# Kernel tuning notes

Measured on AMD Instinct MI355X. Metric: run time of the kernel, lower is better.

## Reference

```python
"""Bidirectional hybrid encoder trunk: DEPTH interleaved layers.

Even layers use 2-D neighbourhood attention over the (ROWS x GRID_W) token grid.
Odd layers use a multi-scale centred pooling mixer (PoolFormer style).
Every layer is followed by a SwiGLU FFN and a gated per-layer input embedding
(Gemma-3n style). Pre-RMSNorm, plain residual adds, one final RMSNorm.

Inputs:  x (BATCH, SEQ, D_MODEL) float32, p (DEPTH, BATCH, SEQ, PLE_DIM) float32,
         plus per-layer parameters.
Output:  (BATCH, SEQ, D_MODEL)
"""
import jax, jax.numpy as jnp
from jax import lax

D_MODEL = 2048
BATCH = 4
SEQ = 2048
DEPTH = 4

GRID_W = 64
N_HEADS = 64
HEAD_DIM = D_MODEL // N_HEADS
WIN_H = 8
WIN_W = 16
POOL_WINDOWS = (2, 4, 8, 16)
N_GROUPS = len(POOL_WINDOWS)
GROUP_CH = D_MODEL // N_GROUPS
D_FF = ((8 * D_MODEL + 3 * 256 - 1) // (3 * 256)) * 256
PLE_DIM = 256
N_MIXERS = 2
N_ATTN = (DEPTH + 1) // 2
N_POOL = DEPTH // 2
RMS_EPS = 1e-6


def rms_norm(x, g):
    xf = x.astype(jnp.float32)
    y = xf * lax.rsqrt(jnp.mean(xf * xf, axis=-1, keepdims=True) + RMS_EPS)
    return (y * g.astype(jnp.float32)).astype(x.dtype)


def neighbourhood_attention(h, w_qkv, b_qkv, w_o, rpb):
    """2-D neighbourhood attention; h (B, S, D), rpb (H, 2*WIN_H-1, 2*WIN_W-1)."""
    B, S, _ = h.shape
    rows = S // GRID_W
    kh = min(WIN_H, rows)
    qkv = (h @ w_qkv + b_qkv).reshape(B, S, 3, N_HEADS, HEAD_DIM)
    q = qkv[:, :, 0] * (HEAD_DIM ** -0.5)
    k = qkv[:, :, 1]
    v = qkv[:, :, 2]

    qc = jnp.arange(GRID_W)[:, None]
    kc = jnp.arange(GRID_W)[None, :]
    c_start = jnp.clip(qc - WIN_W // 2, 0, GRID_W - WIN_W)
    col_mask = (kc >= c_start) & (kc < c_start + WIN_W)
    dc_idx = jnp.clip(kc - qc, -(WIN_W - 1), WIN_W - 1) + (WIN_W - 1)
    mask = jnp.broadcast_to(col_mask[:, None, :], (GRID_W, kh, GRID_W)).reshape(GRID_W, kh * GRID_W)
    neg = jnp.finfo(jnp.float32).min

    def row_block(r):
        r_start = jnp.clip(r - kh // 2, 0, rows - kh)
        qb = lax.dynamic_slice_in_dim(q, r * GRID_W, GRID_W, axis=1)
        kb = lax.dynamic_slice_in_dim(k, r_start * GRID_W, kh * GRID_W, axis=1)
        vb = lax.dynamic_slice_in_dim(v, r_start * GRID_W, kh * GRID_W, axis=1)
        dr_idx = r_start + jnp.arange(kh) - r + (WIN_H - 1)
        bias = rpb[:, dr_idx[None, :, None], dc_idx[:, None, :]]
        bias = bias.reshape(N_HEADS, GRID_W, kh * GRID_W).astype(jnp.float32)
        s = jnp.einsum('bqhd,bkhd->bhqk', qb, kb).astype(jnp.float32) + bias[None]
        s = jnp.where(mask[None, None], s, neg)
        pr = jax.nn.softmax(s, axis=-1).astype(vb.dtype)
        return jnp.einsum('bhqk,bkhd->bqhd', pr, vb)

    o = lax.map(row_block, jnp.arange(rows))
    o = jnp.transpose(o, (1, 0, 2, 3, 4)).reshape(B, S, N_HEADS * HEAD_DIM)
    return o @ w_o


def multiscale_pool(h, w_pool, scale):
    """Centred mean pooling (windows 2/4/8/16 per channel group) minus identity,
    per-group linear map, per-channel scale. h (B, S, D)."""
    B, S, D = h.shape
    hf = h.astype(jnp.float32)
    csum = jnp.concatenate([jnp.zeros((B, 1, D), jnp.float32), lax.cumsum(hf, axis=1)], axis=1)
    csum = csum.reshape(B, S + 1, N_GROUPS, GROUP_CH)
    t = jnp.arange(S)
    means = []
    for g, w in enumerate(POOL_WINDOWS):
        lo = jnp.clip(t - w // 2, 0, S)
        hi = jnp.clip(t + w - w // 2, 0, S)
        cnt = (hi - lo).astype(jnp.float32)
        cg = csum[:, :, g]
        seg = jnp.take(cg, hi, axis=1) - jnp.take(cg, lo, axis=1)
        means.append(seg / cnt[None, :, None])
    pooled = jnp.stack(means, axis=2)
    mixed = (pooled - hf.reshape(B, S, N_GROUPS, GROUP_CH)).astype(h.dtype)
    out = jnp.einsum('bsgc,gce->bsge', mixed, w_pool).reshape(B, S, D)
    return out * scale


def swiglu(h, w_gate, w_up, w_down):
    return (jax.nn.silu(h @ w_gate) * (h @ w_up)) @ w_down


def setup_inputs(seed: int = 0) -> dict:
    key = jax.random.key(seed)
    ks = jax.random.split(key, 24)
    f32 = jnp.float32
    nrm = lambda k, shape, s: jax.random.normal(k, shape, f32) * s
    gain = lambda k, shape: 1.0 + 0.01 * jax.random.normal(k, shape, f32)
    return {
        "x": nrm(ks[0], (BATCH, SEQ, D_MODEL), 1.0),
        "p": nrm(ks[1], (DEPTH, BATCH, SEQ, PLE_DIM), 1.0),
        "attn_norm_g": gain(ks[2], (N_ATTN, D_MODEL)),
        "w_qkv": nrm(ks[3], (N_ATTN, D_MODEL, 3 * D_MODEL), D_MODEL ** -0.5),
        "b_qkv": nrm(ks[4], (N_ATTN, 3 * D_MODEL), 0.01),
        "w_o": nrm(ks[5], (N_ATTN, D_MODEL, D_MODEL), D_MODEL ** -0.5),
        "rpb": nrm(ks[6], (N_ATTN, N_HEADS, 2 * WIN_H - 1, 2 * WIN_W - 1), 0.1),
        "pool_norm_g": gain(ks[7], (N_POOL, D_MODEL)),
        "w_pool": nrm(ks[8], (N_POOL, N_GROUPS, GROUP_CH, GROUP_CH), GROUP_CH ** -0.5),
        "pool_scale": 1.0 + 0.1 * jax.random.normal(ks[9], (N_POOL, D_MODEL), f32),
        "ffn_norm_g": gain(ks[10], (DEPTH, D_MODEL)),
        "w_gate": nrm(ks[11], (DEPTH, D_MODEL, D_FF), D_MODEL ** -0.5),
        "w_up": nrm(ks[12], (DEPTH, D_MODEL, D_FF), D_MODEL ** -0.5),
        "w_down": nrm(ks[13], (DEPTH, D_FF, D_MODEL), D_FF ** -0.5),
        "ple_norm_g": gain(ks[14], (DEPTH, D_MODEL)),
        "w_ple_gate": nrm(ks[15], (DEPTH, D_MODEL, D_MODEL), D_MODEL ** -0.5),
        "b_ple_gate": nrm(ks[16], (DEPTH, D_MODEL), 0.01),
        "w_ple_proj": nrm(ks[17], (DEPTH, PLE_DIM, D_MODEL), PLE_DIM ** -0.5),
        "final_norm_g": gain(ks[18], (D_MODEL,)),
    }


def reference(x, p, attn_norm_g, w_qkv, b_qkv, w_o, rpb, pool_norm_g, w_pool, pool_scale,
              ffn_norm_g, w_gate, w_up, w_down, ple_norm_g, w_ple_gate, b_ple_gate,
              w_ple_proj, final_norm_g):
    for i in range(DEPTH):
        j = i // N_MIXERS
        if i % N_MIXERS == 0:
            x = x + neighbourhood_attention(rms_norm(x, attn_norm_g[j]), w_qkv[j], b_qkv[j], w_o[j], rpb[j])
        else:
            x = x + multiscale_pool(rms_norm(x, pool_norm_g[j]), w_pool[j], pool_scale[j])
        x = x + swiglu(rms_norm(x, ffn_norm_g[i]), w_gate[i], w_up[i], w_down[i])
        gate = jax.nn.sigmoid(rms_norm(x, ple_norm_g[i]) @ w_ple_gate[i] + b_ple_gate[i])
        x = x + (p[i] @ w_ple_proj[i]) * gate
    return rms_norm(x, final_norm_g)
```

## Files before the change

kernel.hip:

```cpp
#include <hip/hip_runtime.h>
#include <hip/hip_cooperative_groups.h>
#include <cstdio>
#include <cstdint>
namespace cg = cooperative_groups;

#define LAS __attribute__((address_space(3)))
typedef unsigned short bf16_t;
typedef short bf16x8 __attribute__((ext_vector_type(8)));
typedef float f32x4 __attribute__((ext_vector_type(4)));
typedef unsigned u32x4 __attribute__((ext_vector_type(4)));
typedef unsigned u32x2 __attribute__((ext_vector_type(2)));

constexpr int D = 2048, NTOK = 8192, SEQ = 2048, DFF = 5632, PLE = 256, NH = 64, HD = 32, DEPTH = 4;
constexpr float RMS_EPS = 1e-6f;
constexpr float LOG2E = 1.4426950408889634f;
constexpr float QSCALE = 0.17677669529663687f * LOG2E;

constexpr size_t MiB = 1u << 20;
constexpr size_t WS_WQK = 0;
constexpr size_t WS_WV = WS_WQK + 32 * MiB;
constexpr size_t WS_WO = WS_WV + 16 * MiB;
constexpr size_t WS_WPOOL = WS_WO + 16 * MiB;
constexpr size_t WS_WGU = WS_WPOOL + 4 * MiB;
constexpr size_t WS_WD = WS_WGU + 176 * MiB;
constexpr size_t WS_WPG = WS_WD + 88 * MiB;
constexpr size_t WS_WPP = WS_WPG + 32 * MiB;
constexpr size_t WS_PB = WS_WPP + 4 * MiB;
constexpr size_t WS_X = WS_PB + 16 * MiB;
constexpr size_t WS_H = WS_X + 64 * MiB;
constexpr size_t WS_QK = WS_H + 32 * MiB;
constexpr size_t WS_VT = WS_QK + 64 * MiB;
constexpr size_t WS_ACT = WS_QK;
constexpr size_t WS_O = WS_VT + 32 * MiB;
constexpr size_t WS_PP = WS_O + 32 * MiB;
constexpr size_t WS_SSQ = WS_PP + 32 * MiB;
constexpr size_t WS_H2 = WS_SSQ + 1 * MiB;
constexpr size_t WS_END = WS_H2 + 32 * MiB;

constexpr int NWAVES = 8;
constexpr int LDS_BYTES = 147456;

namespace pg8 {
constexpr int BM = 256, BK = 64, HALF = 128, HTB = HALF * BK * 2, NXCD = 8, WGM = 8;

__host__ __device__ __forceinline__ int lds_byte(int r, int c) { const int st = (r >> 4) * 2 + (c >> 5), rr = r & 15, cc = c & 31, ob = rr * 64 + cc * 2; return st * 1024 + (ob ^ (((ob >> 9) & 1) << 5)); }
__host__ __device__ __forceinline__ void stage_rc(int b, int& R, int& C) { const int st = b / 1024, sb = b % 1024, swz = sb ^ (((sb >> 9) & 1) << 5); R = (st >> 1) * 16 + swz / 64; C = (st & 1) * 32 + (swz % 64) / 2; }
__host__ __device__ __forceinline__ int perm32(int rho) { const int n = rho >> 4, i = rho & 15; return 8 * (i >> 2) + 4 * n + (i & 3); }

struct Unit { int pm, pn; };
struct Gemm { const bf16_t* A; const bf16_t* Bt; int M, N, K, lda, agrp_shift, agrp_cols; };

struct StaticOrder {
    int nM, nN, nwg, G, c;
    __device__ void init(int M, int N, int G_, int c_) { asm volatile("" : "+s"(c_)); nM = M / BM; nN = N / BM; nwg = nM * nN; G = G_; c = c_; }
    __device__ bool next(int i, Unit& u) const {
        const long L = (long)i * G + c; if (L >= nwg) return false;
        int wgid = (int)L; { const int q = nwg / NXCD, r = nwg % NXCD, xcd = wgid % NXCD, off = wgid / NXCD; wgid = (xcd < r ? xcd * (q + 1) : r * (q + 1) + (xcd - r) * q) + off; }
        const int nig = WGM * nN, gid = wgid / nig, fm = gid * WGM, gsz = (nM - fm) < WGM ? (nM - fm) : WGM;
        u.pm = fm + ((wgid % nig) % gsz); u.pn = (wgid % nig) / gsz; return true;
    }
};

__device__ __forceinline__ unsigned cvt_pk_bf16(float lo, float hi) { unsigned r; asm("v_cvt_pk_bf16_f32 %0, %1, %2" : "=v"(r) : "v"(lo), "v"(hi)); return r; }
__device__ __forceinline__ float bf_lo(unsigned w) { return __builtin_bit_cast(float, w << 16); }
__device__ __forceinline__ float bf_hi(unsigned w) { return __builtin_bit_cast(float, w & 0xffff0000u); }

typedef f32x4 Acc[2][2][4][2];

__device__ __forceinline__ float rms_r(float ssq) { return 1.f / sqrtf(ssq * (1.f / D) + RMS_EPS); }
__device__ __forceinline__ void ssq_add(float* p, float v) { __hip_atomic_fetch_add(p, v, __ATOMIC_RELAXED, __HIP_MEMORY_SCOPE_AGENT); }

struct EpiBf16 {
    bf16_t* O; int ldc; const float* bias; const float* ssq; int nscale_tiles; float bscale;
    __device__ __forceinline__ void operator()(const Acc& acc, const Unit& u, int wr, int wc, int fr, int fq) const {
        const int row0 = u.pm * BM + wr * 64 + fr, col0 = u.pn * BM + wc * 32 + 8 * fq;
        const float bs = (u.pn < nscale_tiles) ? bscale : 1.f;
        f32x4 bv[2][2];
#pragma unroll
        for (int bj = 0; bj < 2; ++bj)
#pragma unroll
            for (int n = 0; n < 2; ++n) bv[bj][n] = bias ? *(const f32x4*)(bias + col0 + bj * HALF + 4 * n) * bs : (f32x4){0.f, 0.f, 0.f, 0.f};
#pragma unroll
        for (int ai = 0; ai < 2; ++ai)
#pragma unroll
            for (int m = 0; m < 4; ++m) {
                const int row = row0 + ai * HALF + m * 16;
                const float rr = ssq ? rms_r(ssq[row]) : 1.f;
                bf16_t* rowp = O + (size_t)row * ldc + col0;
#pragma unroll
                for (int bj = 0; bj < 2; ++bj) {
                    const f32x4 v0 = acc[ai][bj][m][0] * rr + bv[bj][0], v1 = acc[ai][bj][m][1] * rr + bv[bj][1];
                    u32x4 w; w.x = cvt_pk_bf16(v0[0], v0[1]); w.y = cvt_pk_bf16(v0[2], v0[3]); w.z = cvt_pk_bf16(v1[0], v1[1]); w.w = cvt_pk_bf16(v1[2], v1[3]);
                    *(u32x4*)(rowp + bj * HALF) = w;
                }
            }
    }
};

struct EpiVT {
    bf16_t* O; const float* bias; const float* ssq;
    __device__ __forceinline__ void operator()(const Acc& acc, const Unit& u, int wr, int wc, int fr, int fq) const {
        const int row0 = u.pm * BM + wr * 64 + fr, col0 = u.pn * BM + wc * 32 + 8 * fq;
        f32x4 rv[2][2];
#pragma unroll
        for (int bj = 0; bj < 2; ++bj)
#pragma unroll
            for (int n = 0; n < 2; ++n) { const f32x4 s = *(const f32x4*)(ssq + col0 + bj * HALF + 4 * n); rv[bj][n] = (f32x4){rms_r(s[0]), rms_r(s[1]), rms_r(s[2]), rms_r(s[3])}; }
#pragma unroll
        for (int ai = 0; ai < 2; ++ai)
#pragma unroll
            for (int m = 0; m < 4; ++m) {
                const int row = row0 + ai * HALF + m * 16;
                const float br = bias[row];
                bf16_t* rowp = O + (size_t)row * NTOK + col0;
#pragma unroll
                for (int bj = 0; bj < 2; ++bj) {
                    const f32x4 v0 = acc[ai][bj][m][0] * rv[bj][0] + br, v1 = acc[ai][bj][m][1] * rv[bj][1] + br;
                    u32x4 w; w.x = cvt_pk_bf16(v0[0], v0[1]); w.y = cvt_pk_bf16(v0[2], v0[3]); w.z = cvt_pk_bf16(v1[0], v1[1]); w.w = cvt_pk_bf16(v1[2], v1[3]);
                    *(u32x4*)(rowp + bj * HALF) = w;
                }
            }
    }
};

struct EpiResid {
    const float* xin; float* xout; bf16_t* xb; float* ssq_out;
    __device__ __forceinline__ void operator()(const Acc& acc, const Unit& u, int wr, int wc, int fr, int fq) const {
        const int row0 = u.pm * BM + wr * 64 + fr, col0 = u.pn * BM + wc * 32 + 8 * fq;
#pragma unroll
        for (int ai = 0; ai < 2; ++ai)
#pragma unroll
            for (int m = 0; m < 4; ++m) {
                const int row = row0 + ai * HALF + m * 16;
                const size_t off = (size_t)row * D + col0;
                float ss = 0.f;
#pragma unroll
                for (int bj = 0; bj < 2; ++bj) {
                    const f32x4 x0 = *(const f32x4*)(xin + off + bj * HALF) + acc[ai][bj][m][0], x1 = *(const f32x4*)(xin + off + bj * HALF + 4) + acc[ai][bj][m][1];
                    *(f32x4*)(xout + off + bj * HALF) = x0; *(f32x4*)(xout + off + bj * HALF + 4) = x1;
                    u32x4 w; w.x = cvt_pk_bf16(x0[0], x0[1]); w.y = cvt_pk_bf16(x0[2], x0[3]); w.z = cvt_pk_bf16(x1[0], x1[1]); w.w = cvt_pk_bf16(x1[2], x1[3]);
                    *(u32x4*)(xb + off + bj * HALF) = w;
                    ss += (x0[0] * x0[0] + x0[1] * x0[1]) + (x0[2] * x0[2] + x0[3] * x0[3]) + (x1[0] * x1[0] + x1[1] * x1[1]) + (x1[2] * x1[2] + x1[3] * x1[3]);
                }
                ss += __shfl_xor(ss, 16); ss += __shfl_xor(ss, 32);
                if (fq == 0) ssq_add(ssq_out + row, ss);
            }
    }
};

struct EpiGU {
    bf16_t* O; const float* ssq;
    __device__ __forceinline__ void operator()(const Acc& acc, const Unit& u, int wr, int wc, int fr, int fq) const {
        const int row0 = u.pm * BM + wr * 64 + fr, col0 = u.pn * HALF + wc * 32 + 8 * fq;
#pragma unroll
        for (int ai = 0; ai < 2; ++ai)
#pragma unroll
            for (int m = 0; m < 4; ++m) {
                const int row = row0 + ai * HALF + m * 16;
                const float rr = rms_r(ssq[row]);
                float r[8];
#pragma unroll
                for (int n = 0; n < 2; ++n)
#pragma unroll
                    for (int j = 0; j < 4; ++j) {
                        const float g = acc[ai][0][m][n][j] * rr, up = acc[ai][1][m][n][j] * rr;
                        r[n * 4 + j] = g * __builtin_amdgcn_rcpf(1.f + __builtin_amdgcn_exp2f(-g * LOG2E)) * up;
                    }
                u32x4 w; w.x = cvt_pk_bf16(r[0], r[1]); w.y = cvt_pk_bf16(r[2], r[3]); w.z = cvt_pk_bf16(r[4], r[5]); w.w = cvt_pk_bf16(r[6], r[7]);
                *(u32x4*)(O + (size_t)row * DFF + col0) = w;
            }
    }
};

struct EpiPle {
    float* x; bf16_t* xb; const bf16_t* pp; const float* bias; const float* ssq_in; float* ssq_out;
    __device__ __forceinline__ void operator()(const Acc& acc, const Unit& u, int wr, int wc, int fr, int fq) const {
        const int row0 = u.pm * BM + wr * 64 + fr, col0 = u.pn * BM + wc * 32 + 8 * fq;
        f32x4 bv[2][2];
#pragma unroll
        for (int bj = 0; bj < 2; ++bj)
#pragma unroll
            for (int n = 0; n < 2; ++n) bv[bj][n] = *(const f32x4*)(bias + col0 + bj * HALF + 4 * n);
#pragma unroll
        for (int ai = 0; ai < 2; ++ai)
#pragma unroll
            for (int m = 0; m < 4; ++m) {
                const int row = row0 + ai * HALF + m * 16;
                const size_t off = (size_t)row * D + col0;
                const float rr = rms_r(ssq_in[row]);
                float ss = 0.f;
#pragma unroll
                for (int bj = 0; bj < 2; ++bj) {
                    const u32x4 pw = *(const u32x4*)(pp + off + bj * HALF);
                    const f32x4 p0 = {bf_lo(pw.x), bf_hi(pw.x), bf_lo(pw.y), bf_hi(pw.y)}, p1 = {bf_lo(pw.z), bf_hi(pw.z), bf_lo(pw.w), bf_hi(pw.w)};
                    f32x4 x0 = *(const f32x4*)(x + off + bj * HALF), x1 = *(const f32x4*)(x + off + bj * HALF + 4);
                    const f32x4 a0 = acc[ai][bj][m][0] * rr + bv[bj][0], a1 = acc[ai][bj][m][1] * rr + bv[bj][1];
#pragma unroll
                    for (int j = 0; j < 4; ++j) {
                        x0[j] += p0[j] * __builtin_amdgcn_rcpf(1.f + __builtin_amdgcn_exp2f(-a0[j] * LOG2E));
                        x1[j] += p1[j] * __builtin_amdgcn_rcpf(1.f + __builtin_amdgcn_exp2f(-a1[j] * LOG2E));
                    }
                    *(f32x4*)(x + off + bj * HALF) = x0; *(f32x4*)(x + off + bj * HALF + 4) = x1;
                    u32x4 w; w.x = cvt_pk_bf16(x0[0], x0[1]); w.y = cvt_pk_bf16(x0[2], x0[3]); w.z = cvt_pk_bf16(x1[0], x1[1]); w.w = cvt_pk_bf16(x1[2], x1[3]);
                    *(u32x4*)(xb + off + bj * HALF) = w;
                    ss += (x0[0] * x0[0] + x0[1] * x0[1]) + (x0[2] * x0[2] + x0[3] * x0[3]) + (x1[0] * x1[0] + x1[1] * x1[1]) + (x1[2] * x1[2] + x1[3] * x1[3]);
                }
                ss += __shfl_xor(ss, 16); ss += __shfl_xor(ss, 32);
                if (fq == 0) ssq_add(ssq_out + row, ss);
            }
    }
};

template <class Epi>
__device__ __forceinline__ void gemm_phase(LAS unsigned char* lds, const Gemm g, const StaticOrder& S, const Epi& E) {
    int tid = threadIdx.x; asm volatile("" : "+v"(tid));
    const int wid = __builtin_amdgcn_readfirstlane(tid >> 6), lane = tid & 63, wr = wid >> 2, wc = wid & 3, fr = lane & 15, fq = lane >> 4;
    const int K = g.K, nt = K / BK, lda = g.lda;
    unsigned voffA[2], voffB[2];
#pragma unroll
    for (int i = 0; i < 2; ++i) { int R, C; stage_rc(tid * 16 + i * 8192, R, C); const int Rb = (R & ~31) + perm32(R & 31);
        voffA[i] = (unsigned)(R * lda + C) * 2u; voffB[i] = (unsigned)(Rb * K + C) * 2u; }
    const size_t kstep = (size_t)(BK * 2);
    const size_t hstepA = (size_t)HALF * lda * 2, hstepB = (size_t)HALF * K * 2;
    const size_t tstepA = 2 * hstepA, tstepB = 2 * hstepB;
    const unsigned ldsw = (unsigned)wid * 1024u;
    const int aoff = lds_byte(wr * 64 + fr, fq * 8), boff = lds_byte(wc * 32 + fr, fq * 8);
#define PG8_SA(b, h) (((b) * 2 + (h)) * HTB)
#define PG8_SB(b, h) ((4 + (b) * 2 + (h)) * HTB)
#define PG8_STAGE(bufoff, gbase, voff) do { _Pragma("unroll") for (int _i = 0; _i < 2; ++_i) \
        __builtin_amdgcn_global_load_lds((const unsigned*)((const char*)(gbase) + (voff)[_i]), (LAS unsigned*)(lds + (bufoff) + ldsw + _i * 8192), 16, 0, 0); } while (0)
#define PG8_LDA(dst, b, h) do { _Pragma("unroll") for (int m = 0; m < 4; ++m) _Pragma("unroll") for (int k = 0; k < 2; ++k) dst[m][k] = *(const LAS bf16x8*)(lds + PG8_SA(b, h) + aoff + m * 2048 + k * 1024); } while (0)
#define PG8_LDB(dst, b, h) do { _Pragma("unroll") for (int n = 0; n < 2; ++n) _Pragma("unroll") for (int k = 0; k < 2; ++k) dst[n][k] = *(const LAS bf16x8*)(lds + PG8_SB(b, h) + boff + n * 2048 + k * 1024); } while (0)
#define PG8_MMA(ai, bj, At, Bt) do { __builtin_amdgcn_s_setprio(1); _Pragma("unroll") for (int m = 0; m < 4; ++m) _Pragma("unroll") for (int n = 0; n < 2; ++n) _Pragma("unroll") for (int k = 0; k < 2; ++k) \
        acc[ai][bj][m][n] = __builtin_amdgcn_mfma_f32_16x16x32_bf16(Bt[n][k], At[m][k], acc[ai][bj][m][n], 0, 0, 0); __builtin_amdgcn_s_setprio(0); } while (0)
#define PG8_WAIT_V(n) asm volatile("s_waitcnt vmcnt(" #n ")" ::: "memory")
#define PG8_WAIT_L(n) asm volatile("s_waitcnt lgkmcnt(" #n ")" ::: "memory")
#define PG8_BAR __builtin_amdgcn_s_barrier()
#define PG8_SCHED __builtin_amdgcn_sched_barrier(0)
#define PG8_AOFF(u) ((size_t)(u).pm * tstepA + (size_t)(((u).pn >> g.agrp_shift) * g.agrp_cols) * 2)
    Unit cur, nxt; int ui = 0;
    if (!S.next(0, cur)) return;
    f32x4 acc[2][2][4][2];
#pragma unroll
    for (int a = 0; a < 2; ++a)
#pragma unroll
        for (int b = 0; b < 2; ++b)
#pragma unroll
            for (int m = 0; m < 4; ++m)
#pragma unroll
                for (int n = 0; n < 2; ++n) acc[a][b][m][n] = (f32x4){0.f, 0.f, 0.f, 0.f};
    bf16x8 At[4][2], B0[2][2], B1[2][2];
    const char* cA = (const char*)g.A + PG8_AOFF(cur); const char* cB = (const char*)g.Bt + (size_t)cur.pn * tstepB;
    PG8_STAGE(PG8_SB(0, 0), cB, voffB); PG8_STAGE(PG8_SB(0, 1), cB + hstepB, voffB); PG8_STAGE(PG8_SA(0, 0), cA, voffA); PG8_STAGE(PG8_SA(0, 1), cA + hstepA, voffA);
    if (wr == 1) PG8_BAR;
    PG8_WAIT_V(2); PG8_BAR;
    PG8_STAGE(PG8_SB(1, 0), cB + kstep, voffB); PG8_STAGE(PG8_SA(1, 0), cA + kstep, voffA); PG8_STAGE(PG8_SB(1, 1), cB + hstepB + kstep, voffB);
    PG8_WAIT_V(6); PG8_BAR;
    for (;;) {
        const bool has_next = S.next(ui + 1, nxt);
        const char* nA = has_next ? (const char*)g.A + PG8_AOFF(nxt) : cA; const char* nB = has_next ? (const char*)g.Bt + (size_t)nxt.pn * tstepB : cB;
        for (int t = 0; t < nt; t += 2) {
            const bool last = (t == nt - 2);
            const char* a1 = cA + (size_t)(t + 1) * kstep;
            const char* a2 = last ? nA : cA + (size_t)(t + 2) * kstep; const char* b2 = last ? nB : cB + (size_t)(t + 2) * kstep;
            const char* a3 = a2 + kstep; const char* b3 = b2 + kstep;
            PG8_LDB(B0, 0, 0); PG8_LDB(B1, 0, 1); PG8_SCHED; PG8_LDA(At, 0, 0); PG8_STAGE(PG8_SA(1, 1), a1 + hstepA, voffA);
            PG8_WAIT_V(8); PG8_WAIT_L(0); PG8_BAR; PG8_MMA(0, 0, At, B0); PG8_MMA(0, 1, At, B1); PG8_BAR; PG8_SCHED;
            PG8_LDA(At, 0, 1); PG8_STAGE(PG8_SB(0, 0), b2, voffB); PG8_STAGE(PG8_SB(0, 1), b2 + hstepB, voffB); PG8_STAGE(PG8_SA(0, 0), a2, voffA);
            PG8_WAIT_V(8); PG8_WAIT_L(0); PG8_BAR; PG8_MMA(1, 0, At, B0); PG8_MMA(1, 1, At, B1); PG8_BAR; PG8_SCHED;
            PG8_LDB(B0, 1, 0); PG8_LDB(B1, 1, 1); PG8_SCHED; PG8_LDA(At, 1, 0); PG8_STAGE(PG8_SA(0, 1), a2 + hstepA, voffA);
            PG8_WAIT_V(8); PG8_WAIT_L(0); PG8_BAR; PG8_MMA(0, 0, At, B0); PG8_MMA(0, 1, At, B1); PG8_BAR; PG8_SCHED;
            PG8_LDA(At, 1, 1); PG8_STAGE(PG8_SB(1, 0), b3, voffB); PG8_STAGE(PG8_SB(1, 1), b3 + hstepB, voffB); PG8_STAGE(PG8_SA(1, 0), a3, voffA);
            PG8_WAIT_V(8); PG8_WAIT_L(0); PG8_BAR; PG8_MMA(1, 0, At, B0); PG8_MMA(1, 1, At, B1); PG8_BAR; PG8_SCHED;
        }
        if (wr == 0) PG8_BAR;
        E(acc, cur, wr, wc, fr, fq);
        if (!has_next) break;
#pragma unroll
        for (int a = 0; a < 2; ++a)
#pragma unroll
            for (int b = 0; b < 2; ++b)
#pragma unroll
                for (int m = 0; m < 4; ++m)
#pragma unroll
                    for (int n = 0; n < 2; ++n) acc[a][b][m][n] = (f32x4){0.f, 0.f, 0.f, 0.f};
        cur = nxt; cA = nA; cB = nB; ++ui;
        if (wr == 1) PG8_BAR;
    }
    PG8_WAIT_V(0);
    PG8_BAR;
#undef PG8_SA
#undef PG8_SB
#undef PG8_STAGE
#undef PG8_LDA
#undef PG8_LDB
#undef PG8_MMA
#undef PG8_WAIT_V
#undef PG8_WAIT_L
#undef PG8_BAR
#undef PG8_SCHED
#undef PG8_AOFF
}
}

using pg8::cvt_pk_bf16;

__device__ __forceinline__ float wave_sum(float v) {
#pragma unroll
    for (int o = 1; o < 64; o <<= 1) v += __shfl_xor(v, o);
    return v;
}

__device__ __forceinline__ void conv_item(const float* __restrict__ W, int N, bf16_t* __restrict__ WT, int ldk, int mode, int row_off, int n_lo, int nblk,
                                          const float* __restrict__ sn, const float* __restrict__ gk, float sc, LAS float* scr, int item, int lane) {
    const int kb = item / nblk, nb = item % nblk, k0 = 64 * kb, n0 = n_lo + 32 * nb;
    const float s = sc * (sn ? sn[n0 + (lane & 31)] : 1.f);
    const float* wp = W + (size_t)(k0 + (lane >> 5)) * N + n0 + (lane & 31);
    float v[32];
#pragma unroll
    for (int i = 0; i < 32; ++i) v[i] = __builtin_nontemporal_load(wp + (size_t)(2 * i) * N);
#pragma unroll
    for (int i = 0; i < 32; ++i) scr[(2 * i + (lane >> 5)) * 33 + (lane & 31)] = v[i] * s;
    asm volatile("s_waitcnt lgkmcnt(0)" ::: "memory");
    const int c = lane & 7;
    f32x4 g0 = {1.f, 1.f, 1.f, 1.f}, g1 = g0;
    if (gk) { g0 = *(const f32x4*)(gk + k0 + 8 * c); g1 = *(const f32x4*)(gk + k0 + 8 * c + 4); }
    const int nn0 = n0 - n_lo;
    const int drow0 = (mode == 0) ? row_off + nn0 : 256 * (nn0 >> 7) + 128 * (mode - 1) + (nn0 & 127);
#pragma unroll
    for (int j = 0; j < 4; ++j) { const int n = (lane >> 3) + 8 * j; const LAS float* sp = scr + (8 * c) * 33 + n;
        u32x4 o; o.x = cvt_pk_bf16(sp[0 * 33] * g0[0], sp[1 * 33] * g0[1]); o.y = cvt_pk_bf16(sp[2 * 33] * g0[2], sp[3 * 33] * g0[3]);
        o.z = cvt_pk_bf16(sp[4 * 33] * g1[0], sp[5 * 33] * g1[1]); o.w = cvt_pk_bf16(sp[6 * 33] * g1[2], sp[7 * 33] * g1[3]);
        *(u32x4*)(WT + (size_t)(drow0 + n) * ldk + k0 + 8 * c) = o; }
    asm volatile("s_waitcnt lgkmcnt(0)" ::: "memory");
}
__device__ __forceinline__ void conv_mat(const float* W, int K, int N, bf16_t* WT, int mode, int row_off, int n_lo, int n_hi, const float* sn, const float* gk, float sc,
                                         LAS float* scr, int& rot, int gw, int NGW, int lane) {
    const int nblk = (n_hi - n_lo) >> 5, nitems = (K >> 6) * nblk;
    int it = gw - rot; if (it < 0) it += NGW;
    for (; it < nitems; it += NGW) conv_item(W, N, WT, K, mode, row_off, n_lo, nblk, sn, gk, sc, scr, it, lane);
    rot = (rot + nitems) % NGW;
}

__device__ __forceinline__ void xb_ssq_phase(const float* __restrict__ x, bf16_t* __restrict__ xb, float* __restrict__ ssq, int gw, int NGW, int lane) {
    for (int m = gw; m < NTOK; m += NGW) {
        const f32x4* xr = (const f32x4*)(x + (size_t)m * D) + lane;
        f32x4 v[8]; float s = 0.f;
#pragma unroll
        for (int j = 0; j < 8; ++j) { v[j] = xr[64 * j]; s += (v[j].x * v[j].x + v[j].y * v[j].y) + (v[j].z * v[j].z + v[j].w * v[j].w); }
        s = wave_sum(s);
        u32x2* o8 = (u32x2*)(xb + (size_t)m * D) + lane;
#pragma unroll
        for (int j = 0; j < 8; ++j) { u32x2 w; w.x = cvt_pk_bf16(v[j].x, v[j].y); w.y = cvt_pk_bf16(v[j].z, v[j].w); o8[64 * j] = w; }
        if (lane == 0) ssq[m] = s;
    }
}
__device__ __forceinline__ void final_norm_phase(const float* __restrict__ x, const float* __restrict__ ssq, const float* __restrict__ g, float* __restrict__ out, int gtid, int nthr) {
    for (int idx = gtid; idx < NTOK * (D / 4); idx += nthr) {
        const int row = idx >> 9, c4 = idx & 511;
        const float r = pg8::rms_r(ssq[row]);
        ((f32x4*)out)[idx] = ((const f32x4*)x)[idx] * r * ((const f32x4*)g)[c4];
    }
}

__device__ __forceinline__ void poolmix_phase(const bf16_t* __restrict__ XB, const float* __restrict__ ssq, const float* __restrict__ g, bf16_t* __restrict__ MX, int gtid, int nthr) {
    for (int idx = gtid; idx < NTOK * (D / 8); idx += nthr) {
        const int tg = idx >> 8, ch = (idx & 255) * 8, grp = ch >> 9, w = 2 << grp;
        const int t = tg & (SEQ - 1);
        const int lo = max(t - (w >> 1), 0), hi = min(t + w - (w >> 1), SEQ);
        float a[8];
#pragma unroll
        for (int e = 0; e < 8; ++e) a[e] = 0.f;
        const bf16_t* base = XB + (size_t)(tg - t) * D + ch;
        const float* sb = ssq + (tg - t);
        for (int tt = lo; tt < hi; ++tt) {
            const u32x4 v = *(const u32x4*)(base + (size_t)tt * D);
            const float r = pg8::rms_r(sb[tt]);
            a[0] += pg8::bf_lo(v.x) * r; a[1] += pg8::bf_hi(v.x) * r; a[2] += pg8::bf_lo(v.y) * r; a[3] += pg8::bf_hi(v.y) * r;
            a[4] += pg8::bf_lo(v.z) * r; a[5] += pg8::bf_hi(v.z) * r; a[6] += pg8::bf_lo(v.w) * r; a[7] += pg8::bf_hi(v.w) * r;
        }
        const float inv = 1.f / (float)(hi - lo), rs = pg8::rms_r(sb[t]);
        const u32x4 sv = *(const u32x4*)(base + (size_t)t * D);
        const f32x4 g0 = *(const f32x4*)(g + ch), g1 = *(const f32x4*)(g + ch + 4);
        u32x4 o;
        o.x = cvt_pk_bf16((a[0] * inv - pg8::bf_lo(sv.x) * rs) * g0[0], (a[1] * inv - pg8::bf_hi(sv.x) * rs) * g0[1]);
        o.y = cvt_pk_bf16((a[2] * inv - pg8::bf_lo(sv.y) * rs) * g0[2], (a[3] * inv - pg8::bf_hi(sv.y) * rs) * g0[3]);
        o.z = cvt_pk_bf16((a[4] * inv - pg8::bf_lo(sv.z) * rs) * g1[0], (a[5] * inv - pg8::bf_hi(sv.z) * rs) * g1[1]);
        o.w = cvt_pk_bf16((a[6] * inv - pg8::bf_lo(sv.w) * rs) * g1[2], (a[7] * inv - pg8::bf_hi(sv.w) * rs) * g1[3]);
        *(u32x4*)(MX + (size_t)tg * D + ch) = o;
    }
}

__device__ __forceinline__ f32x4 mfma16(bf16x8 a, bf16x8 b, f32x4 c) { return __builtin_amdgcn_mfma_f32_16x16x32_bf16(a, b, c, 0, 0, 0); }

constexpr int AT_K = 0, AT_V = 61440, AT_B = 122880, AT_BCOPY = 3840 + 64;

__device__ __forceinline__ void attn_qblock(const bf16_t* __restrict__ QK, bf16_t* __restrict__ O, LAS unsigned char* lds,
                                            size_t tok0, int r, int r_start, int il0, int j, int h, int ql, int fq) {
    const int cs = (j == 0) ? 0 : (j == 1) ? 8 : (j == 2) ? 24 : 32;
    const int qc = 16 * j + ql;
    const int c_start = min(max(qc - 8, 0), 48);
    const size_t qtok = tok0 + (size_t)r * 64 + qc;
    const bf16x8 qf = *(const bf16x8*)(QK + qtok * 4096 + h * 32 + fq * 8);
    const int t = cs + 8 * (ql >> 2) + (ql & 3);
    const LAS unsigned char* kp = lds + AT_K + (il0 * 64 + t) * 64 + ((fq ^ ((t >> 3) & 3)) * 16);
    const int x0 = cs + 8 * fq - qc + 31;
    const LAS unsigned char* bp = lds + AT_B + (x0 & 3) * AT_BCOPY + ((r_start - r + 7) * 64 + (x0 & ~3)) * 4;
    const LAS unsigned char* vp = lds + AT_V + (il0 * 32 + ql) * 128 + ((((cs >> 3) + fq) ^ ((ql >> 1) & 7)) * 16);
    const int kc0 = cs + 8 * fq - c_start;
    f32x4 sx[8], sy[8];
#pragma unroll
    for (int i = 0; i < 8; ++i) {
        const bf16x8 kx = *(const LAS bf16x8*)(kp + i * 4096), ky = *(const LAS bf16x8*)(kp + i * 4096 + 256);
        const f32x4 z = {0.f, 0.f, 0.f, 0.f};
        sx[i] = mfma16(kx, qf, z); sy[i] = mfma16(ky, qf, z);
    }
    float mx = -INFINITY;
#pragma unroll
    for (int i = 0; i < 8; ++i) {
        const f32x4 b0 = *(const LAS f32x4*)(bp + i * 256), b1 = *(const LAS f32x4*)(bp + i * 256 + 16);
#pragma unroll
        for (int e = 0; e < 4; ++e) {
            const float v = ((unsigned)(kc0 + e) < 16u) ? sx[i][e] + b0[e] : -INFINITY;
            const float w = ((unsigned)(kc0 + e + 4) < 16u) ? sy[i][e] + b1[e] : -INFINITY;
            sx[i][e] = v; sy[i][e] = w; mx = fmaxf(mx, fmaxf(v, w));
        }
    }
    mx = fmaxf(mx, __shfl_xor(mx, 16)); mx = fmaxf(mx, __shfl_xor(mx, 32));
    float l = 0.f;
    f32x4 o0 = {0.f, 0.f, 0.f, 0.f}, o1 = {0.f, 0.f, 0.f, 0.f};
#pragma unroll
    for (int i = 0; i < 8; ++i) {
        float p[8];
#pragma unroll
        for (int e = 0; e < 4; ++e) { p[e] = __builtin_amdgcn_exp2f(sx[i][e] - mx); p[e + 4] = __builtin_amdgcn_exp2f(sy[i][e] - mx); }
        l += ((p[0] + p[1]) + (p[2] + p[3])) + ((p[4] + p[5]) + (p[6] + p[7]));
        u32x4 pw; pw.x = cvt_pk_bf16(p[0], p[1]); pw.y = cvt_pk_bf16(p[2], p[3]); pw.z = cvt_pk_bf16(p[4], p[5]); pw.w = cvt_pk_bf16(p[6], p[7]);
        const bf16x8 pf = __builtin_bit_cast(bf16x8, pw);
        const bf16x8 v0 = *(const LAS bf16x8*)(vp + i * 4096), v1 = *(const LAS bf16x8*)(vp + i * 4096 + 2048);
        o0 = mfma16(v0, pf, o0); o1 = mfma16(v1, pf, o1);
    }
    l += __shfl_xor(l, 16); l += __shfl_xor(l, 32);
    const float inv = 1.f / l;
    bf16_t* op = O + qtok * D + h * 32 + 4 * fq;
    u32x2 w0, w1;
    w0.x = cvt_pk_bf16(o0[0] * inv, o0[1] * inv); w0.y = cvt_pk_bf16(o0[2] * inv, o0[3] * inv);
    w1.x = cvt_pk_bf16(o1[0] * inv, o1[1] * inv); w1.y = cvt_pk_bf16(o1[2] * inv, o1[3] * inv);
    *(u32x2*)op = w0; *(u32x2*)(op + 16) = w1;
}

__device__ __forceinline__ void attn_phase(const bf16_t* __restrict__ QK, const bf16_t* __restrict__ VT, const float* __restrict__ rpb, bf16_t* O, LAS unsigned char* lds, int tid, int wave, int lane) {
    const int ql = lane & 15, fq = lane >> 4;
    for (int u = blockIdx.x; u < 1024; u += gridDim.x) {
        const int h = (u & 7) * 8 + ((u >> 3) & 7), rg = (u >> 6) & 3, b = u >> 8;
        const int r_lo = min(max(8 * rg - 4, 0), 24), r_hi = min(max(8 * rg + 3, 0), 24) + 7, nrows = r_hi - r_lo + 1;
        const size_t tok0 = (size_t)b * SEQ;
        {
            const bf16_t* src = QK + (tok0 + (size_t)r_lo * 64) * 4096 + 2048 + h * 32;
            for (int idx = tid; idx < nrows * 256; idx += NWAVES * 64) {
                const int it = idx >> 2, ch = idx & 3, tt = it & 63;
                const u32x4 v = *(const u32x4*)(src + (size_t)it * 4096 + ch * 8);
                *(LAS u32x4*)(lds + AT_K + it * 64 + ((ch ^ ((tt >> 3) & 3)) * 16)) = v;
            }
        }
        {
            const int d = tid >> 4;
            const bf16_t* src = VT + (size_t)(h * 32 + d) * NTOK + tok0 + (size_t)r_lo * 64;
            for (int ic = tid & 15; ic < nrows * 8; ic += 16) {
                const u32x4 v = *(const u32x4*)(src + ic * 8);
                *(LAS u32x4*)(lds + AT_V + ((ic >> 3) * 32 + d) * 128 + (((ic & 7) ^ ((d >> 1) & 7)) * 16)) = v;
            }
        }
        for (int idx = tid; idx < 4 * 960; idx += NWAVES * 64) {
            const int c = idx / 960, rem = idx - c * 960, dr = rem >> 6, x = rem & 63, xi = x - 16 + c;
            *(LAS float*)(lds + AT_B + c * AT_BCOPY + rem * 4) = (xi >= 0 && xi < 31) ? rpb[(h * 15 + dr) * 31 + xi] * LOG2E : 0.f;
        }
        __syncthreads();
        {
            const int r = 8 * rg + wave, r_start = min(max(r - 4, 0), 24), il0 = r_start - r_lo;
#pragma unroll 1
            for (int j = 0; j < 4; ++j) attn_qblock(QK, O, lds, tok0, r, r_start, il0, j, h, ql, fq);
        }
        __syncthreads();
    }
}

struct Args { const float* in[19]; float* out; unsigned char* ws; };

typedef const __attribute__((address_space(4))) Args* ArgsP;
__device__ __forceinline__ ArgsP get_args() { ArgsP p = (ArgsP)__builtin_amdgcn_kernarg_segment_ptr(); asm volatile("" : "+s"(p)); return p; }
#define WSP(off) ((bf16_t*)(A->ws + (off)))

__global__ void __launch_bounds__(NWAVES * 64, 2) fwd_megakernel(Args args_unused) {
    extern __shared__ __attribute__((aligned(16))) unsigned char lds_raw[];
    LAS unsigned char* lds = (LAS unsigned char*)lds_raw;
    cg::grid_group grid = cg::this_grid();
    const int G = gridDim.x;
#define IDS() int tid_ = threadIdx.x; asm volatile("" : "+v"(tid_)); const int lane = tid_ & 63, wave = __builtin_amdgcn_readfirstlane(tid_ >> 6); \
    const int gw = blockIdx.x * NWAVES + wave, NGW = gridDim.x * NWAVES, gtid = blockIdx.x * (NWAVES * 64) + tid_, nthr = gridDim.x * NWAVES * 64; (void)lane; (void)gw; (void)NGW; (void)gtid; (void)nthr;

    {
        ArgsP A = get_args(); IDS();
        LAS float* scr = (LAS float*)(lds + wave * 16384);
        int rot = 0;
#pragma unroll 1
        for (int j = 0; j < 2; ++j) {
            const float* wq = A->in[3] + (size_t)j * D * 3 * D; const float* ga = A->in[2] + j * D;
            conv_mat(wq, D, 3 * D, WSP(WS_WQK) + (size_t)j * 4096 * D, 0, 0, 0, 2048, nullptr, ga, QSCALE, scr, rot, gw, NGW, lane);
            conv_mat(wq, D, 3 * D, WSP(WS_WQK) + (size_t)j * 4096 * D, 0, 2048, 2048, 4096, nullptr, ga, 1.f, scr, rot, gw, NGW, lane);
            conv_mat(wq, D, 3 * D, WSP(WS_WV) + (size_t)j * D * D, 0, 0, 4096, 6144, nullptr, ga, 1.f, scr, rot, gw, NGW, lane);
            conv_mat(A->in[5] + (size_t)j * D * D, D, D, WSP(WS_WO) + (size_t)j * D * D, 0, 0, 0, D, nullptr, nullptr, 1.f, scr, rot, gw, NGW, lane);
#pragma unroll 1
            for (int gI = 0; gI < 4; ++gI)
                conv_mat(A->in[8] + ((size_t)j * 4 + gI) * 512 * 512, 512, 512, WSP(WS_WPOOL) + (size_t)j * D * 512, 0, gI * 512, 0, 512, A->in[9] + j * D + gI * 512, nullptr, 1.f, scr, rot, gw, NGW, lane);
        }
#pragma unroll 1
        for (int i = 0; i < DEPTH; ++i) {
            bf16_t* wgu_t = WSP(WS_WGU) + (size_t)i * 2 * DFF * D;
            conv_mat(A->in[11] + (size_t)i * D * DFF, D, DFF, wgu_t, 1, 0, 0, DFF, nullptr, A->in[10] + i * D, 1.f, scr, rot, gw, NGW, lane);
            conv_mat(A->in[12] + (size_t)i * D * DFF, D, DFF, wgu_t, 2, 0, 0, DFF, nullptr, A->in[10] + i * D, 1.f, scr, rot, gw, NGW, lane);
            conv_mat(A->in[13] + (size_t)i * DFF * D, DFF, D, WSP(WS_WD) + (size_t)i * D * DFF, 0, 0, 0, D, nullptr, nullptr, 1.f, scr, rot, gw, NGW, lane);
            conv_mat(A->in[15] + (size_t)i * D * D, D, D, WSP(WS_WPG) + (size_t)i * D * D, 0, 0, 0, D, nullptr, A->in[14] + i * D, 1.f, scr, rot, gw, NGW, lane);
            conv_mat(A->in[17] + (size_t)i * PLE * D, PLE, D, WSP(WS_WPP) + (size_t)i * D * PLE, 0, 0, 0, D, nullptr, nullptr, 1.f, scr, rot, gw, NGW, lane);
        }
        const f32x4* p4 = (const f32x4*)A->in[1]; u32x2* pb = (u32x2*)WSP(WS_PB);
        for (int idx = gtid; idx < DEPTH * NTOK * PLE / 4; idx += nthr) {
            const f32x4 v = p4[idx]; u32x2 w; w.x = cvt_pk_bf16(v.x, v.y); w.y = cvt_pk_bf16(v.z, v.w); pb[idx] = w;
        }
        float* ssq = (float*)(A->ws + WS_SSQ);
        for (int idx = gtid; idx < 12 * NTOK; idx += nthr) ssq[NTOK + idx] = 0.f;
        xb_ssq_phase(A->in[0], WSP(WS_H), ssq, gw, NGW, lane);
    }
    grid.sync();

#define SSQ(n) ((float*)(A->ws + WS_SSQ) + (size_t)(n) * NTOK)
#define XBCUR WSP((i & 1) ? WS_H2 : WS_H)
#define XBNXT WSP((i & 1) ? WS_H : WS_H2)
#pragma unroll 1
    for (int i = 0; i < DEPTH; ++i) {
        const int j = i >> 1;
        if ((i & 1) == 0) {
            {
                ArgsP A = get_args();
                pg8::StaticOrder S; S.init(NTOK, 4096, G, (int)blockIdx.x);
                pg8::Gemm g{XBCUR, WSP(WS_WQK) + (size_t)j * 4096 * D, NTOK, 4096, D, D, 0, 0};
                pg8::EpiBf16 E{WSP(WS_QK), 4096, A->in[4] + j * 3 * D, SSQ(3 * i), 8, QSCALE};
                pg8::gemm_phase(lds, g, S, E);
            }
            {
                ArgsP A = get_args();
                pg8::StaticOrder S; S.init(D, NTOK, G, (int)blockIdx.x);
                pg8::Gemm g{WSP(WS_WV) + (size_t)j * D * D, XBCUR, D, NTOK, D, D, 0, 0};
                pg8::EpiVT E{WSP(WS_VT), A->in[4] + j * 3 * D + 4096, SSQ(3 * i)};
                pg8::gemm_phase(lds, g, S, E);
            }
            grid.sync();
            { ArgsP A = get_args(); IDS(); attn_phase(WSP(WS_QK), WSP(WS_VT), A->in[6] + (size_t)j * NH * 15 * 31, WSP(WS_O), lds, tid_, wave, lane); }
            grid.sync();
            {
                ArgsP A = get_args();
                pg8::StaticOrder S; S.init(NTOK, D, G, (int)blockIdx.x);
                pg8::Gemm g{WSP(WS_O), WSP(WS_WO) + (size_t)j * D * D, NTOK, D, D, D, 0, 0};
                pg8::EpiResid E{i == 0 ? A->in[0] : (const float*)(A->ws + WS_X), (float*)(A->ws + WS_X), XBCUR, SSQ(3 * i + 1)};
                pg8::gemm_phase(lds, g, S, E);
            }
            grid.sync();
        } else {
            { ArgsP A = get_args(); IDS(); poolmix_phase(XBCUR, SSQ(3 * i), A->in[7] + j * D, WSP(WS_O), gtid, nthr); }
            grid.sync();
            {
                ArgsP A = get_args();
                pg8::StaticOrder S; S.init(NTOK, D, G, (int)blockIdx.x);
                pg8::Gemm g{WSP(WS_O), WSP(WS_WPOOL) + (size_t)j * D * 512, NTOK, D, 512, D, 1, 512};
                pg8::EpiResid E{(const float*)(A->ws + WS_X), (float*)(A->ws + WS_X), XBCUR, SSQ(3 * i + 1)};
                pg8::gemm_phase(lds, g, S, E);
            }
            grid.sync();
        }
        {
            ArgsP A = get_args();
            pg8::StaticOrder S; S.init(NTOK, 2 * DFF, G, (int)blockIdx.x);
            pg8::Gemm g{XBCUR, WSP(WS_WGU) + (size_t)i * 2 * DFF * D, NTOK, 2 * DFF, D, D, 0, 0};
            pg8::EpiGU E{WSP(WS_ACT), SSQ(3 * i + 1)};
            pg8::gemm_phase(lds, g, S, E);
        }
        {
            ArgsP A = get_args();
            pg8::StaticOrder S; S.init(NTOK, D, G, (int)blockIdx.x);
            pg8::Gemm g{WSP(WS_PB) + (size_t)i * NTOK * PLE, WSP(WS_WPP) + (size_t)i * D * PLE, NTOK, D, PLE, PLE, 0, 0};
            pg8::EpiBf16 E{WSP(WS_PP), D, nullptr, nullptr, 0, 1.f};
            pg8::gemm_phase(lds, g, S, E);
        }
        grid.sync();
        {
            ArgsP A = get_args();
            pg8::StaticOrder S; S.init(NTOK, D, G, (int)blockIdx.x);
            pg8::Gemm g{WSP(WS_ACT), WSP(WS_WD) + (size_t)i * D * DFF, NTOK, D, DFF, DFF, 0, 0};
            pg8::EpiResid E{(const float*)(A->ws + WS_X), (float*)(A->ws + WS_X), XBCUR, SSQ(3 * i + 2)};
            pg8::gemm_phase(lds, g, S, E);
        }
        grid.sync();
        {
            ArgsP A = get_args();
            pg8::StaticOrder S; S.init(NTOK, D, G, (int)blockIdx.x);
            pg8::Gemm g{XBCUR, WSP(WS_WPG) + (size_t)i * D * D, NTOK, D, D, D, 0, 0};
            pg8::EpiPle E{(float*)(A->ws + WS_X), XBNXT, WSP(WS_PP), A->in[16] + i * D, SSQ(3 * i + 2), SSQ(3 * i + 3)};
            pg8::gemm_phase(lds, g, S, E);
        }
        grid.sync();
    }
    { ArgsP A = get_args(); IDS(); final_norm_phase((const float*)(A->ws + WS_X), SSQ(12), A->in[18], A->out, gtid, nthr); }
}

extern "C" void kernel_launch(void* const* d_in, const int* in_sizes, int n_in, void* d_out, int out_size, void* d_ws, size_t ws_size, hipStream_t stream) {
    static int grid = 0;
    if (grid == 0) {
        if (n_in != 19 || out_size != NTOK * D || ws_size < WS_END) { fprintf(stderr, "kernel_launch: unexpected shapes (n_in %d, out %d, ws %zu < %zu)\n", n_in, out_size, ws_size, (size_t)WS_END); grid = -1; return; }
        int dev = 0, cus = 0, per_cu = 0;
        hipGetDevice(&dev);
        hipDeviceGetAttribute(&cus, hipDeviceAttributeMultiprocessorCount, dev);
        if (hipFuncSetAttribute((const void*)fwd_megakernel, hipFuncAttributeMaxDynamicSharedMemorySize, LDS_BYTES) != hipSuccess) { fprintf(stderr, "kernel_launch: hipFuncSetAttribute failed\n"); grid = -1; return; }
        if (hipOccupancyMaxActiveBlocksPerMultiprocessor(&per_cu, (const void*)fwd_megakernel, NWAVES * 64, LDS_BYTES) != hipSuccess || per_cu < 1) { fprintf(stderr, "kernel_launch: occupancy query failed (%d)\n", per_cu); (void)hipGetLastError(); per_cu = 1; }
        grid = cus * per_cu;
    }
    if (grid < 0) return;
    Args a{};
    for (int i = 0; i < 19; ++i) a.in[i] = (const float*)d_in[i];
    a.out = (float*)d_out; a.ws = (unsigned char*)d_ws;
    void* kargs[] = {&a};
    hipError_t e = hipLaunchCooperativeKernel((const void*)fwd_megakernel, dim3(grid), dim3(NWAVES * 64), kargs, LDS_BYTES, stream);
    if (e != hipSuccess) fprintf(stderr, "cooperative launch failed: %s (grid %d)\n", hipGetErrorString(e), grid);
}
```

Measured before the change: 4.133 ms.

## Replace cooperative grid.sync with hierarchical per-XCD atomic barrier

Swaps every in-loop cooperative-groups grid.sync for a custom two-level barrier. Blocks first arrive on a per-XCD counter, then one representative per XCD arrives on a top-level counter, and release flows back through per-XCD generation words. The aim is to cut contention and latency of the single global atomic that grid.sync relies on across the eight XCDs. It adds spin-timeout fallbacks and depends on reading the XCC id from a hardware register, which risks hangs or silent barrier escapes if the counts are wrong.

After: 3.672 ms. -11.2%, faster.

```diff
diff --git a/kernel.hip b/kernel.hip
--- a/kernel.hip
+++ b/kernel.hip
@@ -35,7 +35,8 @@
 constexpr size_t WS_PP = WS_O + 32 * MiB;
 constexpr size_t WS_SSQ = WS_PP + 32 * MiB;
 constexpr size_t WS_H2 = WS_SSQ + 1 * MiB;
-constexpr size_t WS_END = WS_H2 + 32 * MiB;
+constexpr size_t WS_BAR = WS_H2 + 32 * MiB;
+constexpr size_t WS_END = WS_BAR + 1 * MiB;
 
 constexpr int NWAVES = 8;
 constexpr int LDS_BYTES = 147456;
@@ -485,6 +486,62 @@
     }
 }
 
+#define XB_TMO      128
+#define XB_XCNT(j)  (256  + 64 * (j))
+#define XB_XSUB(j)  (1280 + 64 * (j))
+#define XB_XGEN(j)  (2304 + 64 * (j))
+#define XB_TOP      3328
+#define XB_TOPGEN   3392
+#define XCD_BAR_WORDS 3456
+#define XB_SPIN_CAP (1u << 22)
+__device__ __forceinline__ unsigned xb_ld(unsigned* p)              { return __hip_atomic_load(p, __ATOMIC_RELAXED, __HIP_MEMORY_SCOPE_AGENT); }
+__device__ __forceinline__ unsigned xb_add(unsigned* p, unsigned v) { return __hip_atomic_fetch_add(p, v, __ATOMIC_RELAXED, __HIP_MEMORY_SCOPE_AGENT); }
+__device__ __forceinline__ unsigned xb_xcc_id() { return (unsigned)__builtin_amdgcn_s_getreg((3 << 11) | 20) & 0xFu; }
+#define XB_SPIN(cond, bar) do { unsigned _sp = 0; while (cond) { __builtin_amdgcn_s_sleep(1); \
+    if ((++_sp & 255u) == 0u) { if (xb_ld(&(bar)[XB_TMO])) break; if (_sp > XB_SPIN_CAP) { atomicAdd(&(bar)[XB_TMO], 1u); break; } } } } while (0)
+struct XcdBarrier { unsigned* bar; unsigned x; volatile LAS unsigned* st; };
+__device__ __forceinline__ void xcd_barrier_complete(unsigned* bar, unsigned x, unsigned& nloc, unsigned& nx) {
+    const unsigned G = gridDim.x * gridDim.y * gridDim.z;
+    unsigned sum, cnt, mine, sp = 0u;
+    for (;;) {
+        sum = 0u; cnt = 0u; mine = 0u;
+#pragma unroll
+        for (unsigned j = 0; j < 16; ++j) { const unsigned c = xb_ld(&bar[XB_XCNT(j)]); sum += c; cnt += (c > 0u) ? 1u : 0u; mine = (j == x) ? c : mine; }
+        if (sum == G) break;
+        __builtin_amdgcn_s_sleep(1);
+        if ((++sp & 255u) == 0u) { if (xb_ld(&bar[XB_TMO])) break; if (sp > XB_SPIN_CAP) { atomicAdd(&bar[XB_TMO], 1u); break; } }
+    }
+    nloc = mine > 0u ? mine : 1u; nx = cnt > 0u ? cnt : 1u;
+}
+__device__ __forceinline__ void xcd_barrier(const XcdBarrier& b) {
+    asm volatile("s_waitcnt vmcnt(0)" ::: "memory");
+    __syncthreads();
+    if (threadIdx.x == 0) {
+        unsigned* bar = b.bar;
+        __builtin_amdgcn_s_waitcnt(0);
+        unsigned nloc = b.st[0], nx = b.st[1];
+        if (nloc == 0u) { xcd_barrier_complete(bar, b.x, nloc, nx); b.st[0] = nloc; b.st[1] = nx; }
+        const unsigned old = xb_add(&bar[XB_XSUB(b.x)], 1u);
+        const unsigned gen = old / nloc;
+        if (old + 1u == (gen + 1u) * nloc) {
+            __builtin_amdgcn_fence(__ATOMIC_RELEASE, "agent");
+            asm volatile("s_waitcnt vmcnt(0)" ::: "memory");
+            const unsigned og = xb_add(&bar[XB_TOP], 1u);
+            const unsigned tg = og / nx;
+            if (og + 1u == (tg + 1u) * nx) xb_add(&bar[XB_TOPGEN], 1u);
+            else XB_SPIN(xb_ld(&bar[XB_TOPGEN]) == tg, bar);
+            __builtin_amdgcn_fence(__ATOMIC_ACQUIRE, "agent");
+            xb_add(&bar[XB_XGEN(b.x)], 1u);
+            asm volatile("s_waitcnt vmcnt(0)" ::: "memory");
+        } else {
+            XB_SPIN(xb_ld(&bar[XB_XGEN(b.x)]) == gen, bar);
+            __builtin_amdgcn_fence(__ATOMIC_ACQUIRE, "agent");
+            asm volatile("s_waitcnt vmcnt(0)" ::: "memory");
+        }
+    }
+    __syncthreads();
+}
+
 struct Args { const float* in[19]; float* out; unsigned char* ws; };
 
 typedef const __attribute__((address_space(4))) Args* ArgsP;
@@ -496,6 +553,10 @@
     LAS unsigned char* lds = (LAS unsigned char*)lds_raw;
     cg::grid_group grid = cg::this_grid();
     const int G = gridDim.x;
+    volatile LAS unsigned* bar_st = (volatile LAS unsigned*)(lds + LDS_BYTES - 16);
+    if (threadIdx.x == 0) { bar_st[0] = 0u; bar_st[1] = 0u; }
+    __syncthreads();
+#define GRID_BAR() do { ArgsP A_ = get_args(); XcdBarrier b_; b_.bar = (unsigned*)(A_->ws + WS_BAR); b_.x = xb_xcc_id(); b_.st = bar_st; xcd_barrier(b_); } while (0)
 #define IDS() int tid_ = threadIdx.x; asm volatile("" : "+v"(tid_)); const int lane = tid_ & 63, wave = __builtin_amdgcn_readfirstlane(tid_ >> 6); \
     const int gw = blockIdx.x * NWAVES + wave, NGW = gridDim.x * NWAVES, gtid = blockIdx.x * (NWAVES * 64) + tid_, nthr = gridDim.x * NWAVES * 64; (void)lane; (void)gw; (void)NGW; (void)gtid; (void)nthr;
 
@@ -529,9 +590,11 @@
         }
         float* ssq = (float*)(A->ws + WS_SSQ);
         for (int idx = gtid; idx < 12 * NTOK; idx += nthr) ssq[NTOK + idx] = 0.f;
+        if (blockIdx.x == 0) for (int idx = tid_; idx < XCD_BAR_WORDS; idx += NWAVES * 64) ((unsigned*)(A->ws + WS_BAR))[idx] = 0u;
         xb_ssq_phase(A->in[0], WSP(WS_H), ssq, gw, NGW, lane);
     }
     grid.sync();
+    { ArgsP A = get_args(); if (threadIdx.x == 0) (void)xb_add((unsigned*)(A->ws + WS_BAR) + XB_XCNT(xb_xcc_id()), 1u); }
 
 #define SSQ(n) ((float*)(A->ws + WS_SSQ) + (size_t)(n) * NTOK)
 #define XBCUR WSP((i & 1) ? WS_H2 : WS_H)
@@ -554,9 +617,9 @@
                 pg8::EpiVT E{WSP(WS_VT), A->in[4] + j * 3 * D + 4096, SSQ(3 * i)};
                 pg8::gemm_phase(lds, g, S, E);
             }
-            grid.sync();
+            GRID_BAR();
             { ArgsP A = get_args(); IDS(); attn_phase(WSP(WS_QK), WSP(WS_VT), A->in[6] + (size_t)j * NH * 15 * 31, WSP(WS_O), lds, tid_, wave, lane); }
-            grid.sync();
+            GRID_BAR();
             {
                 ArgsP A = get_args();
                 pg8::StaticOrder S; S.init(NTOK, D, G, (int)blockIdx.x);
@@ -564,10 +627,10 @@
                 pg8::EpiResid E{i == 0 ? A->in[0] : (const float*)(A->ws + WS_X), (float*)(A->ws + WS_X), XBCUR, SSQ(3 * i + 1)};
                 pg8::gemm_phase(lds, g, S, E);
             }
-            grid.sync();
+            GRID_BAR();
         } else {
             { ArgsP A = get_args(); IDS(); poolmix_phase(XBCUR, SSQ(3 * i), A->in[7] + j * D, WSP(WS_O), gtid, nthr); }
-            grid.sync();
+            GRID_BAR();
             {
                 ArgsP A = get_args();
                 pg8::StaticOrder S; S.init(NTOK, D, G, (int)blockIdx.x);
@@ -575,7 +638,7 @@
                 pg8::EpiResid E{(const float*)(A->ws + WS_X), (float*)(A->ws + WS_X), XBCUR, SSQ(3 * i + 1)};
                 pg8::gemm_phase(lds, g, S, E);
             }
-            grid.sync();
+            GRID_BAR();
         }
         {
             ArgsP A = get_args();
@@ -591,7 +654,7 @@
             pg8::EpiBf16 E{WSP(WS_PP), D, nullptr, nullptr, 0, 1.f};
             pg8::gemm_phase(lds, g, S, E);
         }
-        grid.sync();
+        GRID_BAR();
         {
             ArgsP A = get_args();
             pg8::StaticOrder S; S.init(NTOK, D, G, (int)blockIdx.x);
@@ -599,7 +662,7 @@
             pg8::EpiResid E{(const float*)(A->ws + WS_X), (float*)(A->ws + WS_X), XBCUR, SSQ(3 * i + 2)};
             pg8::gemm_phase(lds, g, S, E);
         }
-        grid.sync();
+        GRID_BAR();
         {
             ArgsP A = get_args();
             pg8::StaticOrder S; S.init(NTOK, D, G, (int)blockIdx.x);
@@ -607,7 +670,7 @@
             pg8::EpiPle E{(float*)(A->ws + WS_X), XBNXT, WSP(WS_PP), A->in[16] + i * D, SSQ(3 * i + 2), SSQ(3 * i + 3)};
             pg8::gemm_phase(lds, g, S, E);
         }
-        grid.sync();
+        GRID_BAR();
     }
     { ArgsP A = get_args(); IDS(); final_norm_phase((const float*)(A->ws + WS_X), SSQ(12), A->in[18], A->out, gtid, nthr); }
 }
```
